# Optimization experiments

Measured on AMD Instinct MI355X. Metric: run time of the kernel, lower is better.

Reference implementation:

```python
"""Hybrid decoder layer with parallel head groups (Hymba-style integration).

One pre-norm residual layer: RMSNorm -> ONE combined input projection whose
columns are partitioned between two head groups that read the same normalised
input:
  group A: differential attention (8 heads, each two 64-d softmax maps whose
           difference, weighted by a learned lambda, mixes 128-d values;
           per-head RMSNorm and (1 - lambda_init) scaling), causal, ALiBi.
  group B: sliding-window (128) grouped-query attention (16 q heads, 4 kv
           heads) with learned per-head attention sinks, banded blocks, ALiBi.
The group outputs are concatenated (1024 + 1024 = 2048) into ONE output
projection and added to the residual. Then RMSNorm -> dense SwiGLU FFN ->
residual add. A final RMSNorm closes the trunk.

Inputs:  x (BATCH, SEQ, D_MODEL) float32 plus per-layer parameters.
Output:  (BATCH, SEQ, D_MODEL).
"""
import math
import jax, jax.numpy as jnp
from jax import lax
import numpy as np

D_MODEL = 2048
BATCH = 8
SEQ = 2048
DEPTH = 1

HEAD_DIM = 64
MIX_WIDTH = D_MODEL
DIFF_WIDTH = MIX_WIDTH // 2
DIFF_HEADS = DIFF_WIDTH // (2 * HEAD_DIM)
SWA_WIDTH = MIX_WIDTH - DIFF_WIDTH
SWA_Q_HEADS = SWA_WIDTH // HEAD_DIM
SWA_KV_HEADS = SWA_Q_HEADS // 4
SWA_GROUP = SWA_Q_HEADS // SWA_KV_HEADS
WINDOW = 128
Q_BLOCK = 128
D_FF = -(-8 * D_MODEL // (3 * 256)) * 256
RMS_EPS = 1e-5

DIFF_Q_COLS = DIFF_HEADS * 2 * HEAD_DIM
DIFF_K_COLS = DIFF_HEADS * 2 * HEAD_DIM
DIFF_V_COLS = DIFF_HEADS * 2 * HEAD_DIM
SWA_Q_COLS = SWA_Q_HEADS * HEAD_DIM
SWA_K_COLS = SWA_KV_HEADS * HEAD_DIM
SWA_V_COLS = SWA_KV_HEADS * HEAD_DIM
IN_COLS = DIFF_Q_COLS + DIFF_K_COLS + DIFF_V_COLS + SWA_Q_COLS + SWA_K_COLS + SWA_V_COLS


def alibi_slopes(n_heads):
    return np.array([2.0 ** (-8.0 * (h + 1) / n_heads) for h in range(n_heads)], dtype=np.float32)


def lambda_init_fn(layer_idx):
    return 0.8 - 0.6 * math.exp(-0.3 * layer_idx)


def rmsnorm(x, w):
    xf = x.astype(jnp.float32)
    y = xf * lax.rsqrt(jnp.mean(xf * xf, axis=-1, keepdims=True) + RMS_EPS)
    return (y * w.astype(jnp.float32)).astype(x.dtype)


def diff_attention(q, k, v, lq1, lk1, lq2, lk2, subln_w, lambda_init):
    B, S = q.shape[0], q.shape[1]
    nblk = S // Q_BLOCK
    lam = (jnp.exp(jnp.sum(lq1.astype(jnp.float32) * lk1.astype(jnp.float32)))
           - jnp.exp(jnp.sum(lq2.astype(jnp.float32) * lk2.astype(jnp.float32)))
           + lambda_init)
    slopes = jnp.asarray(alibi_slopes(DIFF_HEADS))
    scale = HEAD_DIM ** -0.5
    kpos = jnp.arange(S)
    qb = q.reshape(B, nblk, Q_BLOCK, DIFF_HEADS, 2, HEAD_DIM).transpose(1, 0, 2, 3, 4, 5)

    def one_block(args):
        qblk, n = args
        qpos = n * Q_BLOCK + jnp.arange(Q_BLOCK)
        s = jnp.einsum('bqhcd,bkhcd->bhcqk', qblk, k).astype(jnp.float32) * scale
        dist = (qpos[:, None] - kpos[None, :]).astype(jnp.float32)
        s = s - slopes[None, :, None, None, None] * dist
        s = jnp.where(dist >= 0, s, -jnp.inf)
        p = jax.nn.softmax(s, axis=-1)
        a = p[:, :, 0] - lam * p[:, :, 1]
        return jnp.einsum('bhqk,bkhe->bqhe', a.astype(v.dtype), v)

    o = lax.map(one_block, (qb, jnp.arange(nblk)))
    o = o.transpose(1, 0, 2, 3, 4).reshape(B, S, DIFF_HEADS, 2 * HEAD_DIM)
    o = rmsnorm(o, subln_w) * (1.0 - lambda_init)
    return o.reshape(B, S, DIFF_HEADS * 2 * HEAD_DIM)


def swa_sink_attention(q, k, v, sinks):
    B, S = q.shape[0], q.shape[1]
    nblk = S // WINDOW
    scale = HEAD_DIM ** -0.5
    qb = q.reshape(B, nblk, WINDOW, SWA_KV_HEADS, SWA_GROUP, HEAD_DIM)

    def band(t):
        tp = jnp.pad(t, ((0, 0), (WINDOW, 0), (0, 0), (0, 0)))
        tb = tp.reshape(B, nblk + 1, WINDOW, SWA_KV_HEADS, HEAD_DIM)
        return jnp.concatenate([tb[:, :-1], tb[:, 1:]], axis=2)

    kb, vb = band(k), band(v)
    s = jnp.einsum('bnqhgd,bnkhd->bnhgqk', qb, kb).astype(jnp.float32) * scale
    i = jnp.arange(WINDOW)[:, None]
    j = jnp.arange(2 * WINDOW)[None, :]
    dist = WINDOW + i - j
    blk = jnp.arange(nblk)[:, None, None]
    valid = (dist >= 0) & (dist < WINDOW) & (blk * WINDOW - WINDOW + j >= 0)
    slopes = jnp.asarray(alibi_slopes(SWA_Q_HEADS)).reshape(SWA_KV_HEADS, SWA_GROUP)
    s = s - slopes[:, :, None, None] * dist.astype(jnp.float32)
    s = jnp.where(valid[None, :, None, None], s, -jnp.inf)
    sink = jnp.broadcast_to(
        sinks.astype(jnp.float32).reshape(SWA_KV_HEADS, SWA_GROUP)[None, None, :, :, None, None],
        s.shape[:-1] + (1,))
    p = jax.nn.softmax(jnp.concatenate([s, sink], axis=-1), axis=-1)[..., :-1]
    o = jnp.einsum('bnhgqk,bnkhd->bnqhgd', p.astype(v.dtype), vb)
    return o.reshape(B, S, SWA_Q_HEADS * HEAD_DIM)


def setup_inputs(seed: int = 0) -> dict:
    key = jax.random.key(seed)
    ks = jax.random.split(key, 16)
    f32 = jnp.float32
    nrm = lambda k, shape, s: jax.random.normal(k, shape, f32) * s
    return {
        "x": nrm(ks[0], (BATCH, SEQ, D_MODEL), 1.0),
        "attn_norm_w": 1.0 + nrm(ks[1], (DEPTH, D_MODEL), 0.02),
        "w_in": nrm(ks[2], (DEPTH, D_MODEL, IN_COLS), D_MODEL ** -0.5),
        "lambda_q1": nrm(ks[3], (DEPTH, HEAD_DIM), 0.1),
        "lambda_k1": nrm(ks[4], (DEPTH, HEAD_DIM), 0.1),
        "lambda_q2": nrm(ks[5], (DEPTH, HEAD_DIM), 0.1),
        "lambda_k2": nrm(ks[6], (DEPTH, HEAD_DIM), 0.1),
        "subln_w": 1.0 + nrm(ks[7], (DEPTH, 2 * HEAD_DIM), 0.02),
        "sinks": nrm(ks[8], (DEPTH, SWA_Q_HEADS), 0.5),
        "w_out": nrm(ks[9], (DEPTH, MIX_WIDTH, D_MODEL), MIX_WIDTH ** -0.5),
        "ffn_norm_w": 1.0 + nrm(ks[10], (DEPTH, D_MODEL), 0.02),
        "w_gate": nrm(ks[11], (DEPTH, D_MODEL, D_FF), D_MODEL ** -0.5),
        "w_up": nrm(ks[12], (DEPTH, D_MODEL, D_FF), D_MODEL ** -0.5),
        "w_down": nrm(ks[13], (DEPTH, D_FF, D_MODEL), D_FF ** -0.5),
        "final_norm_w": 1.0 + nrm(ks[14], (D_MODEL,), 0.02),
    }


def reference(x, attn_norm_w, w_in, lambda_q1, lambda_k1, lambda_q2, lambda_k2, subln_w,
              sinks, w_out, ffn_norm_w, w_gate, w_up, w_down, final_norm_w):
    B, S = x.shape[0], x.shape[1]
    splits = np.cumsum([DIFF_Q_COLS, DIFF_K_COLS, DIFF_V_COLS, SWA_Q_COLS, SWA_K_COLS]).tolist()
    for l in range(DEPTH):
        lambda_init = lambda_init_fn(l)
        h = rmsnorm(x, attn_norm_w[l])
        proj = jnp.einsum('bsd,dc->bsc', h, w_in[l])
        qa, ka, va, qs, ksw, vs = jnp.split(proj, splits, axis=-1)
        oa = diff_attention(
            qa.reshape(B, S, DIFF_HEADS, 2, HEAD_DIM),
            ka.reshape(B, S, DIFF_HEADS, 2, HEAD_DIM),
            va.reshape(B, S, DIFF_HEADS, 2 * HEAD_DIM),
            lambda_q1[l], lambda_k1[l], lambda_q2[l], lambda_k2[l], subln_w[l], lambda_init)
        ob = swa_sink_attention(
            qs.reshape(B, S, SWA_Q_HEADS, HEAD_DIM),
            ksw.reshape(B, S, SWA_KV_HEADS, HEAD_DIM),
            vs.reshape(B, S, SWA_KV_HEADS, HEAD_DIM),
            sinks[l])
        mixed = jnp.concatenate([oa, ob], axis=-1)
        x = x + jnp.einsum('bsc,cd->bsd', mixed, w_out[l])
        h = rmsnorm(x, ffn_norm_w[l])
        g = jnp.einsum('bsd,df->bsf', h, w_gate[l])
        u = jnp.einsum('bsd,df->bsf', h, w_up[l])
        x = x + jnp.einsum('bsf,fd->bsd', jax.nn.silu(g) * u, w_down[l])
    return rmsnorm(x, final_norm_w)
```

## Files before the change

### kernel.hip

```cpp
#include <hip/hip_runtime.h>
#include <hip/hip_cooperative_groups.h>
#include <hip/hip_bf16.h>
#include <cstdio>
#include <cstdint>
#include <cmath>
namespace cg = cooperative_groups;
#define MK_N_LAUNCHES 1
namespace pg8 {
#define PG8_LAS __attribute__((address_space(3)))
typedef unsigned short bf16_t;
typedef short bf16x8 __attribute__((ext_vector_type(8)));
typedef float f32x4 __attribute__((ext_vector_type(4)));
typedef unsigned u32x4 __attribute__((ext_vector_type(4)));
constexpr int BM = 256, BK = 64, HALF = 128, HTB = HALF * BK * 2  , STAGE_BYTES = 8 * HTB, NXCD = 8, WGM = 8;

__host__ __device__ __forceinline__ int lds_byte(int r, int c) { const int st = (r >> 4) * 2 + (c >> 5), rr = r & 15, cc = c & 31, ob = rr * 64 + cc * 2; return st * 1024 + (ob ^ (((ob >> 9) & 1) << 5)); }
__host__ __device__ __forceinline__ void stage_rc(int b, int& R, int& C) { const int st = b / 1024, sb = b % 1024, swz = sb ^ (((sb >> 9) & 1) << 5); R = (st >> 1) * 16 + swz / 64; C = (st & 1) * 32 + (swz % 64) / 2; }
__host__ __device__ __forceinline__ int perm32(int rho) { const int n = rho >> 4, i = rho & 15; return 8 * (i >> 2) + 4 * n + (i & 3); }

struct Unit { int pm, pn; };
struct Gemm { const bf16_t* A; const bf16_t* Bt; int M, N, K; };

struct StaticOrder {
    int nM, nN, nwg, G, c;
// ... 63 lines not shown
                w.z = cvt_pk_bf16(silu_mul(g1[0], u1[0]), silu_mul(g1[1], u1[1])); w.w = cvt_pk_bf16(silu_mul(g1[2], u1[2]), silu_mul(g1[3], u1[3]));
                *(u32x4*)(H + (size_t)r * ldh + col0) = w; }
    }
};
template <class Epi, class Sched, bool ALIGN_EPI = false, bool SP2 = false>
__device__ __forceinline__ void gemm_phase(PG8_LAS unsigned char* lds, const Gemm g, const Sched& S, const Epi& E) {
    const int tid = threadIdx.x, wid = __builtin_amdgcn_readfirstlane(tid >> 6), lane = tid & 63, wr = wid >> 2, wc = wid & 3, fr = lane & 15, fq = lane >> 4;
    const int K = g.K, nt = K / BK;
    unsigned voffA[2], voffB[2];
#pragma unroll
    for (int i = 0; i < 2; ++i) { int R, C; stage_rc(tid * 16 + i * 8192, R, C); const int Rb = Epi::PERM ? ((R & ~31) + perm32(R & 31)) : R;
        voffA[i] = (unsigned)(R * K + C) * 2u; voffB[i] = (unsigned)(Rb * K + C) * 2u; }
    const size_t kstep = (size_t)(BK * 2);
    const size_t hstep = (size_t)HALF * K * 2;
    const size_t tstep = 2 * hstep;
    const unsigned ldsw = (unsigned)wid * 1024u;
    const int aoff = lds_byte(wr * 64 + fr, fq * 8), boff = lds_byte(wc * 32 + fr, fq * 8);
#define PG8_SA(b, h) (((b) * 2 + (h)) * HTB)
#define PG8_SB(b, h) ((4 + (b) * 2 + (h)) * HTB)
#define PG8_STAGE(bufoff, gbase, voff) do { _Pragma("unroll") for (int _i = 0; _i < 2; ++_i) \
        __builtin_amdgcn_global_load_lds((const unsigned*)((const char*)(gbase) + (voff)[_i]), (PG8_LAS unsigned*)(lds + (bufoff) + ldsw + _i * 8192), 16, 0, 0); } while (0)
#define PG8_LDA(dst, b, h) do { _Pragma("unroll") for (int m = 0; m < 4; ++m) _Pragma("unroll") for (int k = 0; k < 2; ++k) dst[m][k] = *(const PG8_LAS bf16x8*)(lds + PG8_SA(b, h) + aoff + m * 2048 + k * 1024); } while (0)
#define PG8_LDB(dst, b, h) do { _Pragma("unroll") for (int n = 0; n < 2; ++n) _Pragma("unroll") for (int k = 0; k < 2; ++k) dst[n][k] = *(const PG8_LAS bf16x8*)(lds + PG8_SB(b, h) + boff + n * 2048 + k * 1024); } while (0)
#define PG8_MMA(ai, bj, At, Bt) do { __builtin_amdgcn_s_setprio(1); _Pragma("unroll") for (int m = 0; m < 4; ++m) _Pragma("unroll") for (int n = 0; n < 2; ++n) _Pragma("unroll") for (int k = 0; k < 2; ++k) \
        acc[ai][bj][m][n] = __builtin_amdgcn_mfma_f32_16x16x32_bf16(Bt[n][k], At[m][k], acc[ai][bj][m][n], 0, 0, 0); __builtin_amdgcn_s_setprio(0); } while (0)
#define PG8_WAIT_V(n) asm volatile("s_waitcnt vmcnt(" #n ")" ::: "memory")
#define PG8_WAIT_L(n) asm volatile("s_waitcnt lgkmcnt(" #n ")" ::: "memory")
#define PG8_BAR __builtin_amdgcn_s_barrier()
#define PG8_SCHED __builtin_amdgcn_sched_barrier(0)
    Unit cur, nxt; int ui = 0;
    if (!S.next(0, cur)) return;
    f32x4 acc[2][2][4][2];
#pragma unroll
    for (int a = 0; a < 2; ++a)
#pragma unroll
        for (int b = 0; b < 2; ++b)
#pragma unroll
            for (int m = 0; m < 4; ++m)
#pragma unroll
                for (int n = 0; n < 2; ++n) acc[a][b][m][n] = (f32x4){0.f, 0.f, 0.f, 0.f};
    bf16x8 At[4][2], B0[2][2], B1[2][2];
    const char* cA = (const char*)g.A + (size_t)cur.pm * tstep; const char* cB = (const char*)g.Bt + (size_t)cur.pn * tstep;
    S.a_ready(cur);
    if constexpr (SP2) {
        PG8_STAGE(PG8_SB(0, 0), cB, voffB); PG8_STAGE(PG8_SB(0, 1), cB + hstep, voffB); PG8_STAGE(PG8_SA(0, 0), cA, voffA); PG8_STAGE(PG8_SA(0, 1), cA + hstep, voffA);
        if (wr == 1) PG8_BAR;
        PG8_WAIT_V(2); PG8_BAR;
        PG8_STAGE(PG8_SB(1, 0), cB + kstep, voffB); PG8_STAGE(PG8_SA(1, 0), cA + kstep, voffA); PG8_STAGE(PG8_SB(1, 1), cB + hstep + kstep, voffB);
        PG8_WAIT_V(6); PG8_BAR;
    } else {
        PG8_STAGE(PG8_SB(0, 0), cB, voffB); PG8_STAGE(PG8_SA(0, 0), cA, voffA); PG8_STAGE(PG8_SB(0, 1), cB + hstep, voffB); PG8_STAGE(PG8_SA(0, 1), cA + hstep, voffA);
        if (wr == 1) PG8_BAR;
        PG8_WAIT_V(4); PG8_BAR;
        PG8_STAGE(PG8_SB(1, 0), cB + kstep, voffB); PG8_STAGE(PG8_SA(1, 0), cA + kstep, voffA); PG8_STAGE(PG8_SB(1, 1), cB + hstep + kstep, voffB);
        PG8_WAIT_V(6); PG8_BAR;
    }
    for (;;) {
        const bool has_next = S.next(ui + 1, nxt);
        const char* nA = has_next ? (const char*)g.A + (size_t)nxt.pm * tstep : cA; const char* nB = has_next ? (const char*)g.Bt + (size_t)nxt.pn * tstep : cB;
        for (int t = 0; t < nt; t += 2) {
            const bool last = (t == nt - 2);
            const char* a1 = cA + (size_t)(t + 1) * kstep;
            const char* a2 = last ? nA : cA + (size_t)(t + 2) * kstep; const char* b2 = last ? nB : cB + (size_t)(t + 2) * kstep;
            const char* a3 = a2 + kstep; const char* b3 = b2 + kstep;
            if (last && has_next) S.a_ready(nxt);
            if constexpr (SP2) {
            PG8_LDB(B0, 0, 0); PG8_LDB(B1, 0, 1); PG8_SCHED; PG8_LDA(At, 0, 0); PG8_STAGE(PG8_SA(1, 1), a1 + hstep, voffA);
            PG8_WAIT_V(8); PG8_WAIT_L(0); PG8_BAR; PG8_MMA(0, 0, At, B0); PG8_MMA(0, 1, At, B1); PG8_BAR; PG8_SCHED;
            PG8_LDA(At, 0, 1); PG8_STAGE(PG8_SB(0, 0), b2, voffB); PG8_STAGE(PG8_SB(0, 1), b2 + hstep, voffB); PG8_STAGE(PG8_SA(0, 0), a2, voffA);
            PG8_WAIT_V(8); PG8_WAIT_L(0); PG8_BAR; PG8_MMA(1, 0, At, B0); PG8_MMA(1, 1, At, B1); PG8_BAR; PG8_SCHED;
            PG8_LDB(B0, 1, 0); PG8_LDB(B1, 1, 1); PG8_SCHED; PG8_LDA(At, 1, 0); PG8_STAGE(PG8_SA(0, 1), a2 + hstep, voffA);
            PG8_WAIT_V(8); PG8_WAIT_L(0); PG8_BAR; PG8_MMA(0, 0, At, B0); PG8_MMA(0, 1, At, B1); PG8_BAR; PG8_SCHED;
            PG8_LDA(At, 1, 1); PG8_STAGE(PG8_SB(1, 0), b3, voffB); PG8_STAGE(PG8_SB(1, 1), b3 + hstep, voffB); PG8_STAGE(PG8_SA(1, 0), a3, voffA);
            PG8_WAIT_V(8); PG8_WAIT_L(0); PG8_BAR; PG8_MMA(1, 0, At, B0); PG8_MMA(1, 1, At, B1); PG8_BAR; PG8_SCHED;
            } else {
            PG8_LDB(B0, 0, 0); PG8_SCHED; PG8_LDA(At, 0, 0); PG8_STAGE(PG8_SA(1, 1), a1 + hstep, voffA);
            PG8_WAIT_L(8); PG8_BAR; PG8_WAIT_L(0); PG8_MMA(0, 0, At, B0); PG8_BAR; PG8_SCHED;
            PG8_LDB(B1, 0, 1); PG8_STAGE(PG8_SB(0, 0), b2, voffB);
            PG8_BAR; PG8_WAIT_L(0); PG8_MMA(0, 1, At, B1); PG8_BAR;
            PG8_LDA(At, 0, 1); PG8_STAGE(PG8_SA(0, 0), a2, voffA);
            PG8_BAR; PG8_WAIT_L(0); PG8_MMA(1, 0, At, B0); PG8_BAR; PG8_SCHED;
            PG8_STAGE(PG8_SB(0, 1), b2 + hstep, voffB);
            PG8_WAIT_V(6); PG8_BAR; PG8_MMA(1, 1, At, B1); PG8_BAR;
            PG8_LDB(B0, 1, 0); PG8_SCHED; PG8_LDA(At, 1, 0); PG8_STAGE(PG8_SA(0, 1), a2 + hstep, voffA);
            PG8_WAIT_L(8); PG8_BAR; PG8_WAIT_L(0); PG8_MMA(0, 0, At, B0); PG8_BAR; PG8_SCHED;
            PG8_LDB(B1, 1, 1); PG8_STAGE(PG8_SB(1, 0), b3, voffB);
            PG8_BAR; PG8_WAIT_L(0); PG8_MMA(0, 1, At, B1); PG8_BAR;
            PG8_LDA(At, 1, 1); PG8_STAGE(PG8_SA(1, 0), a3, voffA);
            PG8_BAR; PG8_WAIT_L(0); PG8_MMA(1, 0, At, B0); PG8_BAR; PG8_SCHED;
            PG8_STAGE(PG8_SB(1, 1), b3 + hstep, voffB);
            PG8_WAIT_V(6); PG8_BAR; PG8_MMA(1, 1, At, B1); PG8_BAR;
            }
        }
        if constexpr (ALIGN_EPI) { if (wr == 0) PG8_BAR; }
        if constexpr (!Epi::AFTER_DRAIN) { E(acc, cur, wr, wc, fr, fq); S.done(cur); }
        if (!has_next) break;
#pragma unroll
        for (int a = 0; a < 2; ++a)
#pragma unroll
            for (int b = 0; b < 2; ++b)
#pragma unroll
                for (int m = 0; m < 4; ++m)
#pragma unroll
                    for (int n = 0; n < 2; ++n) acc[a][b][m][n] = (f32x4){0.f, 0.f, 0.f, 0.f};
        cur = nxt; cA = nA; cB = nB; ++ui;
        if constexpr (ALIGN_EPI) { if (wr == 1) PG8_BAR; }
    }
    PG8_WAIT_V(0);
    if constexpr (!ALIGN_EPI) { if (wr == 0) PG8_BAR; }
    PG8_BAR;
    if constexpr (Epi::AFTER_DRAIN) { E.fused(acc, cur, wr, wc, fr, fq, lds, wid, lane); S.done(cur); }
#undef PG8_SA
#undef PG8_SB
#undef PG8_STAGE
#undef PG8_LDA
#undef PG8_LDB
#undef PG8_MMA
#undef PG8_WAIT_V
#undef PG8_WAIT_L
#undef PG8_BAR
#undef PG8_SCHED
}
}
namespace att {
#define ATT_LAS __attribute__((address_space(3)))
typedef unsigned short bf16_t;
typedef short bf16x8 __attribute__((ext_vector_type(8)));
typedef short s16x4 __attribute__((ext_vector_type(4)));
typedef float f32x16 __attribute__((ext_vector_type(16)));
typedef float f32x4 __attribute__((ext_vector_type(4)));
typedef unsigned u32x4 __attribute__((ext_vector_type(4)));
typedef unsigned u32x2 __attribute__((ext_vector_type(2)));
constexpr int SEQ = 2048, PITCH = 4608, OPITCH = 2048;
__device__ __forceinline__ unsigned cvtpk(float lo, float hi) { typedef float f2_t __attribute__((ext_vector_type(2))); typedef __bf16 b2_t __attribute__((ext_vector_type(2))); f2_t v = {lo, hi}; b2_t b = __builtin_convertvector(v, b2_t); return __builtin_bit_cast(unsigned, b); }
__device__ __forceinline__ float swapmax(float m) { auto rr = __builtin_amdgcn_permlane32_swap(__float_as_uint(m), __float_as_uint(m), false, false); return fmaxf(__uint_as_float(rr[0]), __uint_as_float(rr[1])); }
__device__ __forceinline__ float swapsum(float m) { auto rr = __builtin_amdgcn_permlane32_swap(__float_as_uint(m), __float_as_uint(m), false, false); return __uint_as_float(rr[0]) + __uint_as_float(rr[1]); }
__device__ __forceinline__ s16x4 vtr(ATT_LAS const char* p) { return __builtin_bit_cast(s16x4, __builtin_amdgcn_ds_read_tr16_b64_v4i16((ATT_LAS s16x4*)p)); }

struct UnitP {
    int b, q0;
    int qcol, kcol, vcol;
    int kofs;
    float slope2;
    float m_init, l_init;
    int T0, T1;
    int tlo, thi;
    int window;
    int maskall;
    int ocol;
};

template <int DV, int KW>
__device__ __forceinline__ void attn_unit(ATT_LAS char* lds, const bf16_t* __restrict__ P, bf16_t* __restrict__ MIX, const UnitP up, bool diff, float lam, const float* __restrict__ subln_w, int tid) {
    constexpr int KS = KW * 2 + 16, VS = DV * 2 + 64, STG = 64 * KS + 64 * VS;
    constexpr int KCH = KW / 8, VCH = DV / 8, NKC = KCH * 64 / 512, NVC = VCH * 64 / 512, NEB = DV / 32;
    const int lane = tid & 63, wid = __builtin_amdgcn_readfirstlane(tid >> 6), r32 = lane & 31, hi = lane >> 5, wq = wid & 3, g = wid >> 2;
    const int qw = up.q0 + 32 * wq, q = qw + r32;
    const size_t rowbase = (size_t)up.b * SEQ;
    __syncthreads();
    bf16x8 qr[4];
    { const bf16_t* qp = P + (rowbase + q) * PITCH + up.qcol + hi * 8;
#pragma unroll
      for (int d0 = 0; d0 < 4; ++d0) qr[d0] = *(const bf16x8*)(qp + d0 * 16); }
    f32x16 o[NEB];
#pragma unroll
    for (int e = 0; e < NEB; ++e)
#pragma unroll
        for (int r = 0; r < 16; ++r) o[e][r] = 0.f;
    float m = up.l_init != 0.f ? up.m_init + up.slope2 * (float)q : up.m_init, l = hi == 0 ? up.l_init : 0.f;
    u32x4 kreg[NKC], vreg[NVC];
#define ATT_GLOAD(t) do { \
    _Pragma("unroll") for (int i_ = 0; i_ < NKC; ++i_) { const int c_ = tid + 512 * i_, row_ = c_ / KCH, ch_ = c_ % KCH; kreg[i_] = *(const u32x4*)(P + (rowbase + 64 * (t) + row_) * PITCH + up.kcol + ch_ * 8); } \
    _Pragma("unroll") for (int i_ = 0; i_ < NVC; ++i_) { const int c_ = tid + 512 * i_, row_ = c_ / VCH, ch_ = c_ % VCH; vreg[i_] = *(const u32x4*)(P + (rowbase + 64 * (t) + row_) * PITCH + up.vcol + ch_ * 8); } } while (0)
#define ATT_SWRITE(buf) do { \
    _Pragma("unroll") for (int i_ = 0; i_ < NKC; ++i_) { const int c_ = tid + 512 * i_, row_ = c_ / KCH, ch_ = c_ % KCH; *(ATT_LAS u32x4*)(lds + (buf) * STG + row_ * KS + ch_ * 16) = kreg[i_]; } \
    _Pragma("unroll") for (int i_ = 0; i_ < NVC; ++i_) { const int c_ = tid + 512 * i_, row_ = c_ / VCH, ch_ = c_ % VCH; *(ATT_LAS u32x4*)(lds + (buf) * STG + 64 * KS + row_ * VS + ch_ * 16) = vreg[i_]; } } while (0)
    ATT_GLOAD(up.T0); ATT_SWRITE(0);
    __syncthreads();
    const int i16 = lane & 15, vlane = (4 * hi + (i16 >> 2)) * VS + (16 * ((lane >> 4) & 1) + 4 * (i16 & 3)) * 2;
    for (int t = up.T0; t <= up.T1; ++t) {
        const int buf = (t - up.T0) & 1;
        if (t < up.T1) ATT_GLOAD(t + 1);
        if (t >= up.tlo && t <= up.thi) {
            ATT_LAS const char* Kb = lds + buf * STG + up.kofs + r32 * KS + hi * 16;
            ATT_LAS const char* Vb = lds + buf * STG + 64 * KS + vlane;
            f32x16 p0, p1;
            { const float fb = (float)(64 * t + 4 * hi);
#pragma unroll
              for (int r = 0; r < 16; ++r) { const float c = (float)((r & 3) + 8 * (r >> 2)); p0[r] = up.slope2 * (fb + c); p1[r] = up.slope2 * (fb + c + 32.f); } }
#pragma unroll
            for (int d0 = 0; d0 < 4; ++d0) {
                const bf16x8 k0 = *(ATT_LAS const bf16x8*)(Kb + d0 * 32), k1 = *(ATT_LAS const bf16x8*)(Kb + 32 * KS + d0 * 32);
                p0 = __builtin_amdgcn_mfma_f32_32x32x16_bf16(k0, qr[d0], p0, 0, 0, 0);
                p1 = __builtin_amdgcn_mfma_f32_32x32x16_bf16(k1, qr[d0], p1, 0, 0, 0);
            }
            if (up.maskall || t == up.thi) {
                const int kvb = 64 * t + 4 * hi, qlo = q - up.window;
#pragma unroll
                for (int r = 0; r < 16; ++r) { const int kv = kvb + (r & 3) + 8 * (r >> 2);
                    if (kv > q || kv <= qlo) p0[r] = -INFINITY;
                    if (kv + 32 > q || kv + 32 <= qlo) p1[r] = -INFINITY; }
            }
            float rm = fmaxf(p0[0], p1[0]);
#pragma unroll
            for (int r = 1; r < 16; ++r) rm = fmaxf(rm, fmaxf(p0[r], p1[r]));
            rm = swapmax(rm);
            const float mn = fmaxf(m, rm), alpha = __builtin_amdgcn_exp2f(m - mn);
            m = mn;
            float ps = 0.f;
#pragma unroll
            for (int r = 0; r < 16; ++r) { p0[r] = __builtin_amdgcn_exp2f(p0[r] - mn); p1[r] = __builtin_amdgcn_exp2f(p1[r] - mn); ps += p0[r] + p1[r]; }
            l = l * alpha + ps;
#pragma unroll
            for (int e = 0; e < NEB; ++e)
#pragma unroll
                for (int r = 0; r < 16; ++r) o[e][r] *= alpha;
            bf16x8 pa[4];
#pragma unroll
            for (int s = 0; s < 2; ++s) {
                u32x4 w0, w1;
                w0.x = cvtpk(p0[8 * s + 0], p0[8 * s + 1]); w0.y = cvtpk(p0[8 * s + 2], p0[8 * s + 3]); w0.z = cvtpk(p0[8 * s + 4], p0[8 * s + 5]); w0.w = cvtpk(p0[8 * s + 6], p0[8 * s + 7]);
                w1.x = cvtpk(p1[8 * s + 0], p1[8 * s + 1]); w1.y = cvtpk(p1[8 * s + 2], p1[8 * s + 3]); w1.z = cvtpk(p1[8 * s + 4], p1[8 * s + 5]); w1.w = cvtpk(p1[8 * s + 6], p1[8 * s + 7]);
                pa[s] = __builtin_bit_cast(bf16x8, w0); pa[2 + s] = __builtin_bit_cast(bf16x8, w1);
            }
#pragma unroll
            for (int e = 0; e < NEB; ++e)
#pragma unroll
                for (int ks = 0; ks < 4; ++ks) {
                    const s16x4 lo = vtr(Vb + ks * 16 * VS + e * 64), hh = vtr(Vb + ks * 16 * VS + 8 * VS + e * 64);
                    const bf16x8 vf = {lo[0], lo[1], lo[2], lo[3], hh[0], hh[1], hh[2], hh[3]};
                    o[e] = __builtin_amdgcn_mfma_f32_32x32x16_bf16(vf, pa[ks], o[e], 0, 0, 0);
                }
        }
        if (t < up.T1) ATT_SWRITE(buf ^ 1);
        __syncthreads();
    }
#undef ATT_GLOAD
#undef ATT_SWRITE
    const float lt = swapsum(l), inv = 1.f / lt;
    if (!diff) {
        bf16_t* op = MIX + (rowbase + q) * OPITCH + up.ocol + 4 * hi;
#pragma unroll
        for (int e = 0; e < NEB; ++e)
#pragma unroll
            for (int r4 = 0; r4 < 4; ++r4) { u32x2 w; w.x = cvtpk(o[e][4 * r4] * inv, o[e][4 * r4 + 1] * inv); w.y = cvtpk(o[e][4 * r4 + 2] * inv, o[e][4 * r4 + 3] * inv);
                *(u32x2*)(op + e * 32 + 8 * r4) = w; }
    } else {
        ATT_LAS float* xb = (ATT_LAS float*)(lds + wq * (NEB * 16 * 64 * 4)) + lane;
        if (g == 1) { const float sc = lam * inv;
#pragma unroll
            for (int e = 0; e < NEB; ++e)
#pragma unroll
                for (int r = 0; r < 16; ++r) xb[(e * 16 + r) * 64] = o[e][r] * sc; }
        __syncthreads();
        if (g == 0) { float ss = 0.f;
#pragma unroll
            for (int e = 0; e < NEB; ++e)
#pragma unroll
                for (int r = 0; r < 16; ++r) { const float d = o[e][r] * inv - xb[(e * 16 + r) * 64]; o[e][r] = d; ss += d * d; }
            ss = swapsum(ss);
            const float rs = rsqrtf(ss * (1.f / DV) + 1e-5f) * 0.8f;
            bf16_t* op = MIX + (rowbase + q) * OPITCH + up.ocol + 4 * hi;
#pragma unroll
            for (int e = 0; e < NEB; ++e)
#pragma unroll
                for (int r4 = 0; r4 < 4; ++r4) { const f32x4 wv = *(const f32x4*)(subln_w + e * 32 + 8 * r4 + 4 * hi);
                    u32x2 w; w.x = cvtpk(o[e][4 * r4] * rs * wv[0], o[e][4 * r4 + 1] * rs * wv[1]); w.y = cvtpk(o[e][4 * r4 + 2] * rs * wv[2], o[e][4 * r4 + 3] * rs * wv[3]);
                    *(u32x2*)(op + e * 32 + 8 * r4) = w; } }
    }
}
}
constexpr int NWAVES = 8;
#ifndef MK_N_LAUNCHES
#define MK_N_LAUNCHES 1
#endif
constexpr int N_PHASES = 7;
constexpr int BATCH = 8, SEQ = 2048, D = 2048, M = BATCH * SEQ, INC = 4608, DFF = 5632, NGU = 2 * DFF;
constexpr float RMS_EPS = 1e-5f;
constexpr float QSCALE2 = 0.125f * 1.4426950408889634f;
constexpr size_t MiB = 1u << 20;
constexpr size_t WS_PART1 = 1 * MiB, WS_PART2 = 3 * MiB;
constexpr size_t WS_WIN = 8 * MiB, WS_WOUT = 26 * MiB, WS_WGU = 34 * MiB, WS_WDN = 78 * MiB;
constexpr size_t WS_XN = 100 * MiB;
constexpr size_t WS_PROJ = 164 * MiB, WS_MIX = 308 * MiB;
constexpr size_t WS_H = 164 * MiB;
constexpr size_t WS_END = 372 * MiB;
static_assert(WS_H + (size_t)M * DFF * 2 <= WS_END && WS_MIX + (size_t)M * D * 2 <= WS_END && WS_PROJ + (size_t)M * INC * 2 <= WS_MIX, "ws map");
constexpr int RING_BYTES = 131072, LDS_BYTES = 147456;

#define LAS __attribute__((address_space(3)))
typedef unsigned short bf16;
typedef unsigned v4u __attribute__((ext_vector_type(4)));
typedef float f32x4 __attribute__((ext_vector_type(4)));
__device__ __forceinline__ unsigned pk2(float lo, float hi) { return pg8::cvt_pk_bf16(lo, hi); }
__device__ __forceinline__ float wave_sum(float v) {
#pragma unroll
    for (int o = 1; o < 64; o <<= 1) v += __shfl_xor(v, o);
    return v;
}
__device__ __forceinline__ void transpose_item(const float* __restrict__ W, int K, int N, bf16* __restrict__ WT, int dst_row0, const float* __restrict__ kscale, float cscale, LAS float* scr, int k0, int n0, int lane) {
#pragma unroll 8
    for (int i = 0; i < 32; ++i) { const int kk = 2 * i + (lane >> 5); float v = W[(size_t)(k0 + kk) * N + n0 + (lane & 31)] * cscale; if (kscale) v *= kscale[k0 + kk]; scr[kk * 33 + (lane & 31)] = v; }
    asm volatile("s_waitcnt lgkmcnt(0)" ::: "memory");
    const int c = lane & 7;
#pragma unroll
    for (int j = 0; j < 4; ++j) { const int n = (lane >> 3) + 8 * j; const LAS float* s = scr + (8 * c) * 33 + n;
        v4u o; o.x = pk2(s[0 * 33], s[1 * 33]); o.y = pk2(s[2 * 33], s[3 * 33]); o.z = pk2(s[4 * 33], s[5 * 33]); o.w = pk2(s[6 * 33], s[7 * 33]);
        *(v4u*)(WT + (size_t)(dst_row0 + n) * K + k0 + 8 * c) = o; }
    asm volatile("s_waitcnt lgkmcnt(0)" ::: "memory");
}

struct Args { const float* in[15]; float* out; unsigned char* ws; int ph_lo, ph_hi; };
enum { I_X = 0, I_ANW, I_WIN, I_LQ1, I_LK1, I_LQ2, I_LK2, I_SUBLN, I_SINKS, I_WOUT, I_FNW, I_WG, I_WU, I_WD, I_FINW };

__global__ void __launch_bounds__(NWAVES * 64, 2) hymba_fwd(Args args) {
    extern __shared__ __attribute__((aligned(16))) unsigned char lds_raw[];
    cg::grid_group grid = cg::this_grid();
    LAS unsigned char* lds = (LAS unsigned char*)lds_raw;
    const int tid = threadIdx.x, lane = tid & 63, wave = __builtin_amdgcn_readfirstlane(tid >> 6);
    const int G = gridDim.x, bx = blockIdx.x, vcu = (G % 8 == 0) ? (bx % 8) * (G / 8) + bx / 8 : bx;
    unsigned char* ws = args.ws;
    const float* x = args.in[I_X]; float* out = args.out;
    bf16* Win_t = (bf16*)(ws + WS_WIN); bf16* Wout_t = (bf16*)(ws + WS_WOUT); bf16* Wgu_t = (bf16*)(ws + WS_WGU); bf16* Wdn_t = (bf16*)(ws + WS_WDN);
    bf16* XN = (bf16*)(ws + WS_XN); bf16* PROJ = (bf16*)(ws + WS_PROJ); bf16* MIX = (bf16*)(ws + WS_MIX); bf16* HB = (bf16*)(ws + WS_H);
    float* part1 = (float*)(ws + WS_PART1); float* part2 = (float*)(ws + WS_PART2);
    const int lo = args.ph_lo, hi = args.ph_hi;
#define IN(k) (lo <= (k) && (k) < hi)
#define SEAM(k) do { if (IN(k) && IN((k) + 1)) grid.sync(); } while (0)

    if (IN(0)) {
        LAS float* scr = (LAS float*)(lds + wave * 16384);
        const int gw = vcu * NWAVES + wave, NGW = G * NWAVES;
        constexpr int I_IN = (D / 64) * (INC / 32), I_OUT = (D / 64) * (D / 32), I_G = (D / 64) * (DFF / 32), I_DN = (DFF / 64) * (D / 32);
        constexpr int NITEMS = I_IN + I_OUT + 2 * I_G + I_DN;
        for (int it = gw; it < NITEMS; it += NGW) {
            int r = it;
            if (r < I_IN) { const int nblk = INC / 32, k0 = 64 * (r / nblk), n0 = 32 * (r % nblk); const float cs = (n0 < 1024 || (n0 >= 3072 && n0 < 4096)) ? QSCALE2 : 1.f;
                transpose_item(args.in[I_WIN], D, INC, Win_t, n0, nullptr, cs, scr, k0, n0, lane); continue; } r -= I_IN;
            if (r < I_OUT) { const int nblk = D / 32, k0 = 64 * (r / nblk), n0 = 32 * (r % nblk); transpose_item(args.in[I_WOUT], D, D, Wout_t, n0, nullptr, 1.f, scr, k0, n0, lane); continue; } r -= I_OUT;
            if (r < 2 * I_G) { const int up = r >= I_G; if (up) r -= I_G; const int nblk = DFF / 32, k0 = 64 * (r / nblk), n0 = 32 * (r % nblk);
                transpose_item(args.in[up ? I_WU : I_WG], D, DFF, Wgu_t, 256 * (n0 / 128) + 128 * up + (n0 % 128), args.in[I_FNW], 1.f, scr, k0, n0, lane); continue; } r -= 2 * I_G;
            { const int nblk = D / 32, k0 = 64 * (r / nblk), n0 = 32 * (r % nblk); transpose_item(args.in[I_WD], DFF, D, Wdn_t, n0, nullptr, 1.f, scr, k0, n0, lane); }
        }
        const f32x4* wn = (const f32x4*)args.in[I_ANW] + lane;
        for (int m = gw; m < M; m += NGW) {
            const f32x4* xr = (const f32x4*)(x + (size_t)m * D) + lane;
            f32x4 v[8]; float s = 0.f;
#pragma unroll
            for (int j = 0; j < 8; ++j) { v[j] = xr[64 * j]; s += (v[j].x * v[j].x + v[j].y * v[j].y) + (v[j].z * v[j].z + v[j].w * v[j].w); }
            const float rstd = rsqrtf(wave_sum(s) * (1.f / D) + RMS_EPS);
            unsigned long long* o8 = (unsigned long long*)(XN + (size_t)m * D) + lane;
#pragma unroll
            for (int j = 0; j < 8; ++j) { const f32x4 w = wn[64 * j]; o8[64 * j] = (unsigned long long)pk2(v[j].x * rstd * w.x, v[j].y * rstd * w.y) | ((unsigned long long)pk2(v[j].z * rstd * w.z, v[j].w * rstd * w.w) << 32); }
        }
        __syncthreads();
    }
    SEAM(0);
    if (IN(1)) {
        pg8::Gemm g{XN, Win_t, M, INC, D}; pg8::StaticOrder S; S.init(M, INC, G, bx);
        pg8::EpiStore E{PROJ, INC};
        pg8::gemm_phase<pg8::EpiStore, pg8::StaticOrder, true, true>(lds, g, S, E);
    }
    SEAM(1);
    if (IN(2)) {
        const float* lq1 = args.in[I_LQ1]; const float* lk1 = args.in[I_LK1]; const float* lq2 = args.in[I_LQ2]; const float* lk2 = args.in[I_LK2];
        const float s1 = wave_sum(lq1[lane] * lk1[lane]), s2 = wave_sum(lq2[lane] * lk2[lane]);
        const float lam = expf(s1) - expf(s2) + 0.2f;
        const int wq = wave & 3, gsel = wave >> 2;
        for (int i = vcu; i < 512; i += G) {
            const int bh = i >> 3, xq = i & 7, b = bh >> 3, h = bh & 7;
#pragma unroll 1
            for (int k = 0; k < 2; ++k) {
                const int qblk = k ? 15 - xq : xq;
                att::UnitP up; up.b = b; up.q0 = 128 * qblk; up.qcol = h * 128 + gsel * 64; up.kcol = 1024 + h * 128; up.vcol = 2048 + h * 128; up.kofs = gsel * 128;
                up.slope2 = exp2f(-(float)(h + 1)) * 1.4426950408889634f; up.m_init = -1e30f; up.l_init = 0.f;
                up.T0 = 0; up.T1 = 2 * qblk + 1; up.tlo = 0; up.thi = (up.q0 + 32 * wq) >> 6; up.window = 1 << 20; up.maskall = 0; up.ocol = h * 128;
                att::attn_unit<128, 128>((LAS char*)lds, PROJ, MIX, up, true, lam, args.in[I_SUBLN], tid);
            }
        }
        for (int i = vcu; i < 1024; i += G) {
            const int qblk = i & 15, pair = (i >> 4) & 1, hkv = (i >> 5) & 3, b = i >> 7, hq = hkv * 4 + pair * 2 + gsel, a = 2 * qblk;
            att::UnitP up; up.b = b; up.q0 = 128 * qblk; up.qcol = 3072 + hq * 64; up.kcol = 4096 + hkv * 64; up.vcol = 4352 + hkv * 64; up.kofs = 0;
            up.slope2 = exp2f(-0.5f * (float)(hq + 1)) * 1.4426950408889634f; up.m_init = args.in[I_SINKS][hq] * 1.4426950408889634f; up.l_init = 1.f;
            up.T0 = a - 2 < 0 ? 0 : a - 2; up.T1 = a + 1; up.tlo = a - 2 + (wq >> 1); up.thi = a + (wq >> 1); up.window = 128; up.maskall = 1; up.ocol = 1024 + hq * 64;
            att::attn_unit<64, 64>((LAS char*)lds, PROJ, MIX, up, false, 0.f, nullptr, tid);
        }
        __syncthreads();
    }
    SEAM(2);
    if (IN(3)) {
        pg8::Gemm g{MIX, Wout_t, M, D, D}; pg8::StaticOrder S; S.init(M, D, G, bx);
        pg8::EpiResid E{x, out, XN, part1, D};
        pg8::gemm_phase<pg8::EpiResid, pg8::StaticOrder, true, true>(lds, g, S, E);
    }
    SEAM(3);
    if (IN(4)) {
        pg8::Gemm g{XN, Wgu_t, M, NGU, D}; pg8::StaticOrder S; S.init(M, NGU, G, bx);
        pg8::EpiSwiGLU E{HB, DFF, part1, 1.f / D, RMS_EPS};
        pg8::gemm_phase<pg8::EpiSwiGLU, pg8::StaticOrder, true, true>(lds, g, S, E);
    }
    SEAM(4);
    if (IN(5)) {
        pg8::Gemm g{HB, Wdn_t, M, D, DFF}; pg8::StaticOrder S; S.init(M, D, G, bx);
        pg8::EpiResid E{out, out, nullptr, part2, D};
        pg8::gemm_phase<pg8::EpiResid, pg8::StaticOrder, true, true>(lds, g, S, E);
    }
    SEAM(5);
    if (IN(6)) {
        const int gw = vcu * NWAVES + wave, NGW = G * NWAVES;
        const f32x4* wn = (const f32x4*)args.in[I_FINW] + lane;
        for (int m = gw; m < M; m += NGW) {
            const float s = wave_sum(lane < 32 ? part2[(size_t)m * 32 + lane] : 0.f);
            const float rstd = rsqrtf(s * (1.f / D) + RMS_EPS);
            f32x4* xr = (f32x4*)(out + (size_t)m * D) + lane;
#pragma unroll
            for (int j = 0; j < 8; ++j) { const f32x4 v = xr[64 * j], w = wn[64 * j]; xr[64 * j] = v * rstd * w; }
        }
    }
#undef IN
#undef SEAM
}

extern "C" void kernel_launch(void* const* d_in, const int* in_sizes, int n_in, void* d_out, int out_size, void* d_ws, size_t ws_size, hipStream_t stream) {
    static int grid = 0;
    if (grid == 0) {
        if (n_in != 15 || out_size != M * D || ws_size < WS_END) { fprintf(stderr, "kernel_launch: unexpected shapes (n_in %d out %d ws %zu)\n", n_in, out_size, ws_size); grid = -1; return; }
        int dev = 0, cus = 0, per_cu = 0;
        hipGetDevice(&dev); hipDeviceGetAttribute(&cus, hipDeviceAttributeMultiprocessorCount, dev);
        if (hipFuncSetAttribute((const void*)hymba_fwd, hipFuncAttributeMaxDynamicSharedMemorySize, LDS_BYTES) != hipSuccess) { fprintf(stderr, "kernel_launch: hipFuncSetAttribute failed\n"); grid = -1; return; }
        if (hipOccupancyMaxActiveBlocksPerMultiprocessor(&per_cu, (const void*)hymba_fwd, NWAVES * 64, LDS_BYTES) != hipSuccess || per_cu < 1) { fprintf(stderr, "kernel_launch: occupancy query says %d\n", per_cu); per_cu = 1; }
        (void)hipGetLastError();
        grid = cus * 1;
        fprintf(stderr, "kernel_launch: grid %d (cus %d, per_cu %d)\n", grid, cus, per_cu);
    }
    if (grid < 0) return;
    Args a{};
    for (int i = 0; i < 15; ++i) a.in[i] = (const float*)d_in[i];
    a.out = (float*)d_out; a.ws = (unsigned char*)d_ws;
#if MK_N_LAUNCHES == 1
    a.ph_lo = 0; a.ph_hi = N_PHASES;
    void* kargs[] = {&a};
    hipError_t e = hipLaunchCooperativeKernel((const void*)hymba_fwd, dim3(grid), dim3(NWAVES * 64), kargs, LDS_BYTES, stream);
    if (e != hipSuccess) fprintf(stderr, "kernel_launch: cooperative launch failed: %s\n", hipGetErrorString(e));
#else
    for (int p = 0; p < N_PHASES; ++p) { a.ph_lo = p; a.ph_hi = p + 1; hipLaunchKernelGGL(hymba_fwd, dim3(grid), dim3(NWAVES * 64), LDS_BYTES, stream, a); }
#endif
}
```

Baseline: 1.873 ms.

## Pipeline attention K/V via direct-to-LDS DMA, lazy softmax rescale, wider weight transpose

Attention K/V tiles are now fetched with global_load_lds into a 4-stage swizzled LDS ring, replacing the register-staged double buffer, and waits use explicit vmcnt barriers. The PV MFMA is split between the two wave groups, with one group lagging a tile to overlap with QK. Online softmax now rescales only when the running max grows by more than 8, and ALiBi bias offsets are precomputed. The weight-transpose prologue switches to 64x64 tiles with vector nontemporal loads. PROBE_PHASE repeat macros are added for timing, and they are inactive by default.

```diff
diff --git a/kernel.hip b/kernel.hip
--- a/kernel.hip
+++ b/kernel.hip
@@ -239,45 +239,70 @@
 
 template <int DV, int KW>
 __device__ __forceinline__ void attn_unit(ATT_LAS char* lds, const bf16_t* __restrict__ P, bf16_t* __restrict__ MIX, const UnitP up, bool diff, float lam, const float* __restrict__ subln_w, int tid) {
-    constexpr int KS = KW * 2 + 16, VS = DV * 2 + 64, STG = 64 * KS + 64 * VS;
-    constexpr int KCH = KW / 8, VCH = DV / 8, NKC = KCH * 64 / 512, NVC = VCH * 64 / 512, NEB = DV / 32;
+    static_assert(KW == DV && (KW == 128 || KW == 64), "tile geometry");
+    constexpr int ROWB = KW * 2, CPR = ROWB / 16, RPP = 1024 / ROWB, NP = 64 / RPP / 8, TILEB = 64 * ROWB, STG = 2 * TILEB, NSTG = 4, NEB = DV / 32, NI = 2 * NP;
+    constexpr bool WIDE = (KW == 128);
     const int lane = tid & 63, wid = __builtin_amdgcn_readfirstlane(tid >> 6), r32 = lane & 31, hi = lane >> 5, wq = wid & 3, g = wid >> 2;
     const int qw = up.q0 + 32 * wq, q = qw + r32;
     const size_t rowbase = (size_t)up.b * SEQ;
     __syncthreads();
+    unsigned kso[NP], vso[NP];
+#pragma unroll
+    for (int i = 0; i < NP; ++i) { const int piece = wid + 8 * i, row = RPP * piece + lane / CPR, slot = lane % CPR;
+        const int kch = WIDE ? (slot ^ (row & 15)) : (slot ^ ((row >> 1) & 7));
+        const int vch = ((((slot >> 2) ^ (WIDE ? (row & 3) : ((row >> 1) & 1))) << 2) | (slot & 3));
+        kso[i] = (unsigned)(row * PITCH + up.kcol + kch * 8); vso[i] = (unsigned)(row * PITCH + up.vcol + vch * 8); }
+    const bf16_t* Pb = P + rowbase * PITCH;
+#define ATT_DMA(t, sg) do { const bf16_t* tb_ = Pb + (size_t)(t) * 64 * PITCH; \
+    _Pragma("unroll") for (int i_ = 0; i_ < NP; ++i_) { \
+        __builtin_amdgcn_global_load_lds((const unsigned*)(tb_ + kso[i_]), (ATT_LAS unsigned*)(lds + (sg) * STG + (wid + 8 * i_) * 1024), 16, 0, 0); \
+        __builtin_amdgcn_global_load_lds((const unsigned*)(tb_ + vso[i_]), (ATT_LAS unsigned*)(lds + (sg) * STG + TILEB + (wid + 8 * i_) * 1024), 16, 0, 0); } } while (0)
     bf16x8 qr[4];
     { const bf16_t* qp = P + (rowbase + q) * PITCH + up.qcol + hi * 8;
 #pragma unroll
       for (int d0 = 0; d0 < 4; ++d0) qr[d0] = *(const bf16x8*)(qp + d0 * 16); }
+#pragma unroll
+    for (int j = 0; j < 2; ++j) if (up.T0 + j <= up.T1) ATT_DMA(up.T0 + j, j);
     f32x16 o[NEB];
 #pragma unroll
     for (int e = 0; e < NEB; ++e)
 #pragma unroll
         for (int r = 0; r < 16; ++r) o[e][r] = 0.f;
-    float m = up.l_init != 0.f ? up.m_init + up.slope2 * (float)q : up.m_init, l = hi == 0 ? up.l_init : 0.f;
-    u32x4 kreg[NKC], vreg[NVC];
-#define ATT_GLOAD(t) do { \
-    _Pragma("unroll") for (int i_ = 0; i_ < NKC; ++i_) { const int c_ = tid + 512 * i_, row_ = c_ / KCH, ch_ = c_ % KCH; kreg[i_] = *(const u32x4*)(P + (rowbase + 64 * (t) + row_) * PITCH + up.kcol + ch_ * 8); } \
-    _Pragma("unroll") for (int i_ = 0; i_ < NVC; ++i_) { const int c_ = tid + 512 * i_, row_ = c_ / VCH, ch_ = c_ % VCH; vreg[i_] = *(const u32x4*)(P + (rowbase + 64 * (t) + row_) * PITCH + up.vcol + ch_ * 8); } } while (0)
-#define ATT_SWRITE(buf) do { \
-    _Pragma("unroll") for (int i_ = 0; i_ < NKC; ++i_) { const int c_ = tid + 512 * i_, row_ = c_ / KCH, ch_ = c_ % KCH; *(ATT_LAS u32x4*)(lds + (buf) * STG + row_ * KS + ch_ * 16) = kreg[i_]; } \
-    _Pragma("unroll") for (int i_ = 0; i_ < NVC; ++i_) { const int c_ = tid + 512 * i_, row_ = c_ / VCH, ch_ = c_ % VCH; *(ATT_LAS u32x4*)(lds + (buf) * STG + 64 * KS + row_ * VS + ch_ * 16) = vreg[i_]; } } while (0)
-    ATT_GLOAD(up.T0); ATT_SWRITE(0);
-    __syncthreads();
-    const int i16 = lane & 15, vlane = (4 * hi + (i16 >> 2)) * VS + (16 * ((lane >> 4) & 1) + 4 * (i16 & 3)) * 2;
-    for (int t = up.T0; t <= up.T1; ++t) {
-        const int buf = (t - up.T0) & 1;
-        if (t < up.T1) ATT_GLOAD(t + 1);
-        if (t >= up.tlo && t <= up.thi) {
-            ATT_LAS const char* Kb = lds + buf * STG + up.kofs + r32 * KS + hi * 16;
-            ATT_LAS const char* Vb = lds + buf * STG + 64 * KS + vlane;
+    float mhat = up.l_init != 0.f ? up.m_init + up.slope2 * (float)q : 0.f, l = hi == 0 ? up.l_init : 0.f;
+    float cb[16];
+#pragma unroll
+    for (int r = 0; r < 16; ++r) cb[r] = up.slope2 * (float)((r & 3) + 8 * (r >> 2));
+    int kad[4];
+#pragma unroll
+    for (int d0 = 0; d0 < 4; ++d0) { const int c = (up.kofs >> 4) + 2 * d0 + hi; kad[d0] = r32 * ROWB + ((WIDE ? (c ^ (r32 & 15)) : (c ^ ((r32 >> 1) & 7))) << 4); }
+    const int i16 = lane & 15, q4 = i16 >> 2, vsw = WIDE ? q4 : (q4 >> 1);
+    const int vlane = TILEB + (4 * hi + q4) * ROWB + 32 * ((lane >> 4) & 1) + 8 * (i16 & 3);
+    int vad[NEB];
+#pragma unroll
+    for (int e = 0; e < NEB; ++e) vad[e] = vlane + ((e ^ vsw) << 6);
+    bf16x8 pa[4];
+#define ATT_PV(sgi) do { ATT_LAS const char* Sv_ = lds + (sgi) * STG; \
+    _Pragma("unroll") for (int e = 0; e < NEB; ++e) _Pragma("unroll") for (int ks = 0; ks < 4; ++ks) { \
+        const s16x4 lo = vtr(Sv_ + vad[e] + ks * 16 * ROWB), hh = vtr(Sv_ + vad[e] + ks * 16 * ROWB + 8 * ROWB); \
+        const bf16x8 vf = {lo[0], lo[1], lo[2], lo[3], hh[0], hh[1], hh[2], hh[3]}; \
+        o[e] = __builtin_amdgcn_mfma_f32_32x32x16_bf16(vf, pa[ks], o[e], 0, 0, 0); } } while (0)
+    for (int t = up.T0; t <= up.T1 + 1; ++t) {
+        const int sg = (t - up.T0) & (NSTG - 1);
+        if (t + 1 <= up.T1) { if (NI == 4) asm volatile("s_waitcnt vmcnt(4) lgkmcnt(0)" ::: "memory"); else asm volatile("s_waitcnt vmcnt(2) lgkmcnt(0)" ::: "memory"); }
+        else asm volatile("s_waitcnt vmcnt(0) lgkmcnt(0)" ::: "memory");
+        __builtin_amdgcn_s_barrier();
+        asm volatile("" ::: "memory");
+        if (t + 2 <= up.T1) ATT_DMA(t + 2, (sg + 2) & (NSTG - 1));
+        if (g == 1 && t - 1 >= up.tlo && t - 1 <= up.thi && t - 1 >= up.T0) ATT_PV((sg + NSTG - 1) & (NSTG - 1));
+        if (t >= up.tlo && t <= up.thi && t <= up.T1) {
+            ATT_LAS const char* Sb = lds + sg * STG;
             f32x16 p0, p1;
-            { const float fb = (float)(64 * t + 4 * hi);
-#pragma unroll
-              for (int r = 0; r < 16; ++r) { const float c = (float)((r & 3) + 8 * (r >> 2)); p0[r] = up.slope2 * (fb + c); p1[r] = up.slope2 * (fb + c + 32.f); } }
+            { const float base0 = up.slope2 * (float)(64 * t + 4 * hi) - mhat, base1 = base0 + 32.f * up.slope2;
+#pragma unroll
+              for (int r = 0; r < 16; ++r) { p0[r] = cb[r] + base0; p1[r] = cb[r] + base1; } }
 #pragma unroll
             for (int d0 = 0; d0 < 4; ++d0) {
-                const bf16x8 k0 = *(ATT_LAS const bf16x8*)(Kb + d0 * 32), k1 = *(ATT_LAS const bf16x8*)(Kb + 32 * KS + d0 * 32);
+                const bf16x8 k0 = *(ATT_LAS const bf16x8*)(Sb + kad[d0]), k1 = *(ATT_LAS const bf16x8*)(Sb + kad[d0] + 32 * ROWB);
                 p0 = __builtin_amdgcn_mfma_f32_32x32x16_bf16(k0, qr[d0], p0, 0, 0, 0);
                 p1 = __builtin_amdgcn_mfma_f32_32x32x16_bf16(k1, qr[d0], p1, 0, 0, 0);
             }
@@ -288,21 +313,24 @@
                     if (kv > q || kv <= qlo) p0[r] = -INFINITY;
                     if (kv + 32 > q || kv + 32 <= qlo) p1[r] = -INFINITY; }
             }
-            float rm = fmaxf(p0[0], p1[0]);
-#pragma unroll
-            for (int r = 1; r < 16; ++r) rm = fmaxf(rm, fmaxf(p0[r], p1[r]));
-            rm = swapmax(rm);
-            const float mn = fmaxf(m, rm), alpha = __builtin_amdgcn_exp2f(m - mn);
-            m = mn;
+            float ra = fmaxf(fmaxf(p0[0], p0[1]), p1[0]), rb = fmaxf(fmaxf(p0[2], p0[3]), p1[1]); ra = fmaxf(fmaxf(ra, p1[2]), p1[3]);
+#pragma unroll
+            for (int r = 4; r < 16; r += 4) { ra = fmaxf(fmaxf(ra, p0[r]), p0[r + 1]); rb = fmaxf(fmaxf(rb, p0[r + 2]), p0[r + 3]); ra = fmaxf(fmaxf(ra, p1[r]), p1[r + 1]); rb = fmaxf(fmaxf(rb, p1[r + 2]), p1[r + 3]); }
+            const float rm = swapmax(fmaxf(ra, rb));
+            if (__any(rm > 8.f)) {
+                const float dl = fmaxf(rm, 0.f), alpha = __builtin_amdgcn_exp2f(-dl);
+                mhat += dl; l *= alpha;
+#pragma unroll
+                for (int r = 0; r < 16; ++r) { p0[r] -= dl; p1[r] -= dl; }
+#pragma unroll
+                for (int e = 0; e < NEB; ++e)
+#pragma unroll
+                    for (int r = 0; r < 16; ++r) o[e][r] *= alpha;
+            }
             float ps = 0.f;
 #pragma unroll
-            for (int r = 0; r < 16; ++r) { p0[r] = __builtin_amdgcn_exp2f(p0[r] - mn); p1[r] = __builtin_amdgcn_exp2f(p1[r] - mn); ps += p0[r] + p1[r]; }
-            l = l * alpha + ps;
-#pragma unroll
-            for (int e = 0; e < NEB; ++e)
-#pragma unroll
-                for (int r = 0; r < 16; ++r) o[e][r] *= alpha;
-            bf16x8 pa[4];
+            for (int r = 0; r < 16; ++r) { p0[r] = __builtin_amdgcn_exp2f(p0[r]); p1[r] = __builtin_amdgcn_exp2f(p1[r]); ps += p0[r] + p1[r]; }
+            l += ps;
 #pragma unroll
             for (int s = 0; s < 2; ++s) {
                 u32x4 w0, w1;
@@ -310,20 +338,14 @@
                 w1.x = cvtpk(p1[8 * s + 0], p1[8 * s + 1]); w1.y = cvtpk(p1[8 * s + 2], p1[8 * s + 3]); w1.z = cvtpk(p1[8 * s + 4], p1[8 * s + 5]); w1.w = cvtpk(p1[8 * s + 6], p1[8 * s + 7]);
                 pa[s] = __builtin_bit_cast(bf16x8, w0); pa[2 + s] = __builtin_bit_cast(bf16x8, w1);
             }
-#pragma unroll
-            for (int e = 0; e < NEB; ++e)
-#pragma unroll
-                for (int ks = 0; ks < 4; ++ks) {
-                    const s16x4 lo = vtr(Vb + ks * 16 * VS + e * 64), hh = vtr(Vb + ks * 16 * VS + 8 * VS + e * 64);
-                    const bf16x8 vf = {lo[0], lo[1], lo[2], lo[3], hh[0], hh[1], hh[2], hh[3]};
-                    o[e] = __builtin_amdgcn_mfma_f32_32x32x16_bf16(vf, pa[ks], o[e], 0, 0, 0);
-                }
-        }
-        if (t < up.T1) ATT_SWRITE(buf ^ 1);
-        __syncthreads();
-    }
-#undef ATT_GLOAD
-#undef ATT_SWRITE
+            if (g == 0) ATT_PV(sg);
+        }
+    }
+#undef ATT_PV
+#undef ATT_DMA
+    asm volatile("s_waitcnt vmcnt(0) lgkmcnt(0)" ::: "memory");
+    __builtin_amdgcn_s_barrier();
+    asm volatile("" ::: "memory");
     const float lt = swapsum(l), inv = 1.f / lt;
     if (!diff) {
         bf16_t* op = MIX + (rowbase + q) * OPITCH + up.ocol + 4 * hi;
@@ -386,13 +408,18 @@
     return v;
 }
 __device__ __forceinline__ void transpose_item(const float* __restrict__ W, int K, int N, bf16* __restrict__ WT, int dst_row0, const float* __restrict__ kscale, float cscale, LAS float* scr, int k0, int n0, int lane) {
-#pragma unroll 8
-    for (int i = 0; i < 32; ++i) { const int kk = 2 * i + (lane >> 5); float v = W[(size_t)(k0 + kk) * N + n0 + (lane & 31)] * cscale; if (kscale) v *= kscale[k0 + kk]; scr[kk * 33 + (lane & 31)] = v; }
+    f32x4 v[16];
+    const float* src = W + (size_t)(k0 + (lane >> 4)) * N + n0 + 4 * (lane & 15);
+#pragma unroll
+    for (int i = 0; i < 16; ++i) v[i] = __builtin_nontemporal_load((const f32x4*)(src + (size_t)(4 * i) * N));
+#pragma unroll
+    for (int i = 0; i < 16; ++i) { const int kk = 4 * i + (lane >> 4); float sc = cscale; if (kscale) sc *= kscale[k0 + kk];
+        LAS float* d = scr + kk * 65 + 4 * (lane & 15); d[0] = v[i].x * sc; d[1] = v[i].y * sc; d[2] = v[i].z * sc; d[3] = v[i].w * sc; }
     asm volatile("s_waitcnt lgkmcnt(0)" ::: "memory");
     const int c = lane & 7;
 #pragma unroll
-    for (int j = 0; j < 4; ++j) { const int n = (lane >> 3) + 8 * j; const LAS float* s = scr + (8 * c) * 33 + n;
-        v4u o; o.x = pk2(s[0 * 33], s[1 * 33]); o.y = pk2(s[2 * 33], s[3 * 33]); o.z = pk2(s[4 * 33], s[5 * 33]); o.w = pk2(s[6 * 33], s[7 * 33]);
+    for (int j = 0; j < 8; ++j) { const int n = (lane >> 3) + 8 * j; const LAS float* s = scr + (8 * c) * 65 + n;
+        v4u o; o.x = pk2(s[0 * 65], s[1 * 65]); o.y = pk2(s[2 * 65], s[3 * 65]); o.z = pk2(s[4 * 65], s[5 * 65]); o.w = pk2(s[6 * 65], s[7 * 65]);
         *(v4u*)(WT + (size_t)(dst_row0 + n) * K + k0 + 8 * c) = o; }
     asm volatile("s_waitcnt lgkmcnt(0)" ::: "memory");
 }
@@ -414,22 +441,28 @@
     const int lo = args.ph_lo, hi = args.ph_hi;
 #define IN(k) (lo <= (k) && (k) < hi)
 #define SEAM(k) do { if (IN(k) && IN((k) + 1)) grid.sync(); } while (0)
-
-    if (IN(0)) {
-        LAS float* scr = (LAS float*)(lds + wave * 16384);
+#ifndef PROBE_PHASE
+#define PROBE_PHASE -1
+#endif
+#define REP(k) for (int rep_ = 0; rep_ < ((PROBE_PHASE == (k)) ? 2 : 1); ++rep_, ((PROBE_PHASE == (k)) && rep_ < 2 ? (grid.sync(), 0) : 0))
+
+    REP(0) if (IN(0)) {
+        LAS float* scr = (LAS float*)(lds + wave * 16640);
         const int gw = vcu * NWAVES + wave, NGW = G * NWAVES;
-        constexpr int I_IN = (D / 64) * (INC / 32), I_OUT = (D / 64) * (D / 32), I_G = (D / 64) * (DFF / 32), I_DN = (DFF / 64) * (D / 32);
+        constexpr int I_IN = (D / 64) * (INC / 64), I_OUT = (D / 64) * (D / 64), I_G = (D / 64) * (DFF / 64), I_DN = (DFF / 64) * (D / 64);
         constexpr int NITEMS = I_IN + I_OUT + 2 * I_G + I_DN;
+        for (int rp_ = 0; rp_ < (PROBE_PHASE == 10 ? 2 : 1); ++rp_)
         for (int it = gw; it < NITEMS; it += NGW) {
             int r = it;
-            if (r < I_IN) { const int nblk = INC / 32, k0 = 64 * (r / nblk), n0 = 32 * (r % nblk); const float cs = (n0 < 1024 || (n0 >= 3072 && n0 < 4096)) ? QSCALE2 : 1.f;
+            if (r < I_IN) { const int nblk = INC / 64, k0 = 64 * (r / nblk), n0 = 64 * (r % nblk); const float cs = (n0 < 1024 || (n0 >= 3072 && n0 < 4096)) ? QSCALE2 : 1.f;
                 transpose_item(args.in[I_WIN], D, INC, Win_t, n0, nullptr, cs, scr, k0, n0, lane); continue; } r -= I_IN;
-            if (r < I_OUT) { const int nblk = D / 32, k0 = 64 * (r / nblk), n0 = 32 * (r % nblk); transpose_item(args.in[I_WOUT], D, D, Wout_t, n0, nullptr, 1.f, scr, k0, n0, lane); continue; } r -= I_OUT;
-            if (r < 2 * I_G) { const int up = r >= I_G; if (up) r -= I_G; const int nblk = DFF / 32, k0 = 64 * (r / nblk), n0 = 32 * (r % nblk);
+            if (r < I_OUT) { const int nblk = D / 64, k0 = 64 * (r / nblk), n0 = 64 * (r % nblk); transpose_item(args.in[I_WOUT], D, D, Wout_t, n0, nullptr, 1.f, scr, k0, n0, lane); continue; } r -= I_OUT;
+            if (r < 2 * I_G) { const int up = r >= I_G; if (up) r -= I_G; const int nblk = DFF / 64, k0 = 64 * (r / nblk), n0 = 64 * (r % nblk);
                 transpose_item(args.in[up ? I_WU : I_WG], D, DFF, Wgu_t, 256 * (n0 / 128) + 128 * up + (n0 % 128), args.in[I_FNW], 1.f, scr, k0, n0, lane); continue; } r -= 2 * I_G;
-            { const int nblk = D / 32, k0 = 64 * (r / nblk), n0 = 32 * (r % nblk); transpose_item(args.in[I_WD], DFF, D, Wdn_t, n0, nullptr, 1.f, scr, k0, n0, lane); }
+            { const int nblk = D / 64, k0 = 64 * (r / nblk), n0 = 64 * (r % nblk); transpose_item(args.in[I_WD], DFF, D, Wdn_t, n0, nullptr, 1.f, scr, k0, n0, lane); }
         }
         const f32x4* wn = (const f32x4*)args.in[I_ANW] + lane;
+        for (int rp_ = 0; rp_ < (PROBE_PHASE == 11 ? 2 : 1); ++rp_)
         for (int m = gw; m < M; m += NGW) {
             const f32x4* xr = (const f32x4*)(x + (size_t)m * D) + lane;
             f32x4 v[8]; float s = 0.f;
@@ -443,13 +476,13 @@
         __syncthreads();
     }
     SEAM(0);
-    if (IN(1)) {
+    REP(1) if (IN(1)) {
         pg8::Gemm g{XN, Win_t, M, INC, D}; pg8::StaticOrder S; S.init(M, INC, G, bx);
         pg8::EpiStore E{PROJ, INC};
         pg8::gemm_phase<pg8::EpiStore, pg8::StaticOrder, true, true>(lds, g, S, E);
     }
     SEAM(1);
-    if (IN(2)) {
+    REP(2) if (IN(2)) {
         const float* lq1 = args.in[I_LQ1]; const float* lk1 = args.in[I_LK1]; const float* lq2 = args.in[I_LQ2]; const float* lk2 = args.in[I_LK2];
         const float s1 = wave_sum(lq1[lane] * lk1[lane]), s2 = wave_sum(lq2[lane] * lk2[lane]);
         const float lam = expf(s1) - expf(s2) + 0.2f;
@@ -475,25 +508,25 @@
         __syncthreads();
     }
     SEAM(2);
-    if (IN(3)) {
+    REP(3) if (IN(3)) {
         pg8::Gemm g{MIX, Wout_t, M, D, D}; pg8::StaticOrder S; S.init(M, D, G, bx);
         pg8::EpiResid E{x, out, XN, part1, D};
         pg8::gemm_phase<pg8::EpiResid, pg8::StaticOrder, true, true>(lds, g, S, E);
     }
     SEAM(3);
-    if (IN(4)) {
+    REP(4) if (IN(4)) {
         pg8::Gemm g{XN, Wgu_t, M, NGU, D}; pg8::StaticOrder S; S.init(M, NGU, G, bx);
         pg8::EpiSwiGLU E{HB, DFF, part1, 1.f / D, RMS_EPS};
         pg8::gemm_phase<pg8::EpiSwiGLU, pg8::StaticOrder, true, true>(lds, g, S, E);
     }
     SEAM(4);
-    if (IN(5)) {
+    REP(5) if (IN(5)) {
         pg8::Gemm g{HB, Wdn_t, M, D, DFF}; pg8::StaticOrder S; S.init(M, D, G, bx);
         pg8::EpiResid E{out, out, nullptr, part2, D};
         pg8::gemm_phase<pg8::EpiResid, pg8::StaticOrder, true, true>(lds, g, S, E);
     }
     SEAM(5);
-    if (IN(6)) {
+    REP(6) if (IN(6)) {
         const int gw = vcu * NWAVES + wave, NGW = G * NWAVES;
         const f32x4* wn = (const f32x4*)args.in[I_FINW] + lane;
         for (int m = gw; m < M; m += NGW) {
```

Result: faster. 1.784 ms (-4.8%).
